# Performance work log

Measured on AMD Instinct MI355X. Metric: run time of the kernel, lower is better.

## Reference

```python
"""Two-layer hybrid decoder trunk with parallel head groups (Hymba-style).

Each layer is one mixer sub-layer. The normalised residual stream is adaLN-modulated by a
per-sequence conditioning vector c. A single combined input projection feeds two parallel
head groups:
  * group A: RWKV-7 time mixing (8 heads x 64) with data-dependent vector decay and a
    generalised delta-rule state update;
  * group B: forgetting attention, FoX (8 heads x 64): causal softmax attention with a
    cumulative log-forget-gate bias, evaluated over 128-query blocks.
The projection also produces a SiLU gate path of the full mixing width (Mamba-style). Branch
outputs are concatenated over head groups, multiplied by the SiLU gate, and passed through a
single output projection. The residual update is DeepNorm post-LN:
  x <- LN(alpha * x + (1 + gate_c) * sublayer(x)).

Inputs:
  x : (BATCH, SEQ, D_MODEL) float32
  c : (BATCH, D_MODEL) float32
  per-layer parameters stacked on a leading DEPTH axis.
Output:
  (BATCH, SEQ, D_MODEL)
"""
import jax, jax.numpy as jnp
from jax import lax

D_MODEL = 1024
BATCH = 2
SEQ = 16384
DEPTH = 2

HEAD_DIM = 64
RWKV_WIDTH = D_MODEL // 2
FOX_WIDTH = D_MODEL - RWKV_WIDTH
MIX_WIDTH = RWKV_WIDTH + FOX_WIDTH
RWKV_HEADS = RWKV_WIDTH // HEAD_DIM
FOX_HEADS = FOX_WIDTH // HEAD_DIM
DECAY_LORA = 64
ICLR_LORA = 64
Q_BLOCK = 128
LN_EPS = 1e-5
GN_EPS = 64e-5
DEEPNORM_ALPHA = (2 * DEPTH) ** 0.25
DEEPNORM_BETA = (8 * DEPTH) ** -0.25

RW_R0 = 0
RW_K0 = RW_R0 + RWKV_WIDTH
RW_V0 = RW_K0 + RWKV_WIDTH
RW_WD0 = RW_V0 + RWKV_WIDTH
RW_AD0 = RW_WD0 + DECAY_LORA
RW_END = RW_AD0 + ICLR_LORA
FX_Q0 = RW_END
FX_K0 = FX_Q0 + FOX_WIDTH
FX_V0 = FX_K0 + FOX_WIDTH
FX_F0 = FX_V0 + FOX_WIDTH
FX_END = FX_F0 + FOX_HEADS
GATE0 = FX_END
P_TOTAL = GATE0 + MIX_WIDTH


def _layer_norm(x, g, b, eps=LN_EPS):
    x32 = x.astype(jnp.float32)
    mu = jnp.mean(x32, axis=-1, keepdims=True)
    var = jnp.mean(jnp.square(x32 - mu), axis=-1, keepdims=True)
    return ((x32 - mu) * lax.rsqrt(var + eps)).astype(x.dtype) * g + b


def _rwkv7_scan(r, decay, k, v, kk, kka):
    """RWKV-7 recurrence. All inputs (B, T, H, N) float32.
    S_t = S_{t-1} diag(w_t) - (S_{t-1} kk_t)(kk_t*a_t)^T + v_t k_t^T ;  y_t = S_t r_t
    S: (B, H, N_v, N_k)."""
    B, T, H, N = r.shape

    def step(S, inp):
        r_t, w_t, k_t, v_t, kk_t, b_t = inp
        sa = jnp.einsum('bhvk,bhk->bhv', S, kk_t)
        S = (S * w_t[:, :, None, :]
             - sa[..., None] * b_t[:, :, None, :]
             + v_t[..., None] * k_t[:, :, None, :])
        y = jnp.einsum('bhvk,bhk->bhv', S, r_t)
        return S, y

    S0 = jnp.zeros((B, H, N, N), jnp.float32)
    xs = (jnp.moveaxis(r, 1, 0), jnp.moveaxis(decay, 1, 0), jnp.moveaxis(k, 1, 0),
          jnp.moveaxis(v, 1, 0), jnp.moveaxis(kk, 1, 0), jnp.moveaxis(kka, 1, 0))
    _, ys = lax.scan(step, S0, xs)
    return jnp.moveaxis(ys, 0, 1)


def _fox_attention(q, k, v, log_f):
    """Forgetting attention. q,k,v: (B, T, H, D); log_f: (B, T, H) float32.
    logit[t,s] = q_t.k_s/sqrt(D) + sum_{s<j<=t} log f_j, causal; swept in Q_BLOCK query blocks."""
    B, T, H, D = q.shape
    qh = q.transpose(0, 2, 1, 3)
    kh = k.transpose(0, 2, 1, 3)
    vh = v.transpose(0, 2, 1, 3)
    cum = jnp.cumsum(log_f, axis=1).transpose(0, 2, 1)
    key_pos = jnp.arange(T)
    scale = D ** -0.5

    def block(i):
        start = i * Q_BLOCK
        qb = lax.dynamic_slice_in_dim(qh, start, Q_BLOCK, axis=2)
        cb = lax.dynamic_slice_in_dim(cum, start, Q_BLOCK, axis=2)
        s = (jnp.einsum('bhqd,bhkd->bhqk', qb, kh).astype(jnp.float32) * scale
             + cb[..., None] - cum[:, :, None, :])
        q_pos = start + jnp.arange(Q_BLOCK)
        s = jnp.where(q_pos[:, None] >= key_pos[None, :], s, -jnp.inf)
        p = jax.nn.softmax(s, axis=-1)
        return jnp.einsum('bhqk,bhkd->bhqd', p.astype(vh.dtype), vh)

    out = lax.map(block, jnp.arange(T // Q_BLOCK))
    return out.transpose(1, 0, 3, 2, 4).reshape(B, T, H * D)


def _hybrid_layer(x, c, w_ada, b_ada, w_in, rwkv_mix, w0, w_up, a0, a_up, k_k, k_a, r_k,
                  gn_g, gn_b, fox_bf, w_out, ln_g, ln_b):
    B, T, _ = x.shape
    mod = c @ w_ada + b_ada
    shift, scale, gate = jnp.split(mod, 3, axis=-1)
    h = x * (1.0 + scale[:, None, :]) + shift[:, None, :]

    proj = h @ w_in

    rw = proj[..., :RW_END]
    rw_prev = jnp.pad(rw, ((0, 0), (1, 0), (0, 0)))[:, :-1]
    rw = rw + (rw_prev - rw) * rwkv_mix
    hs = (B, T, RWKV_HEADS, HEAD_DIM)
    r = rw[..., RW_R0:RW_K0].astype(jnp.float32)
    k = rw[..., RW_K0:RW_V0].astype(jnp.float32)
    v = rw[..., RW_V0:RW_WD0].astype(jnp.float32)
    w_low = rw[..., RW_WD0:RW_AD0].astype(jnp.float32)
    a_low = rw[..., RW_AD0:RW_END].astype(jnp.float32)
    w_log = -jax.nn.softplus(-(w0 + jnp.tanh(w_low) @ w_up)) - 0.5
    decay = jnp.exp(-jnp.exp(w_log))
    a = jax.nn.sigmoid(a0 + a_low @ a_up)
    kk = (k * k_k).reshape(hs)
    kk = kk / jnp.maximum(jnp.sqrt(jnp.sum(kk * kk, axis=-1, keepdims=True)), 1e-12)
    k = k * (1.0 + (a - 1.0) * k_a)
    r_h, k_h, v_h, a_h = r.reshape(hs), k.reshape(hs), v.reshape(hs), a.reshape(hs)
    y_a = _rwkv7_scan(r_h, decay.reshape(hs), k_h, v_h, kk, kk * a_h)
    mu = jnp.mean(y_a, axis=-1, keepdims=True)
    var = jnp.mean(jnp.square(y_a - mu), axis=-1, keepdims=True)
    y_a = ((y_a - mu) * lax.rsqrt(var + GN_EPS)).reshape(B, T, RWKV_WIDTH) * gn_g + gn_b
    bonus = jnp.sum(r_h * k_h * r_k.reshape(RWKV_HEADS, HEAD_DIM), axis=-1, keepdims=True) * v_h
    y_a = (y_a + bonus.reshape(B, T, RWKV_WIDTH)).astype(x.dtype)

    fs = (B, T, FOX_HEADS, HEAD_DIM)
    q_f = proj[..., FX_Q0:FX_K0].reshape(fs)
    k_f = proj[..., FX_K0:FX_V0].reshape(fs)
    v_f = proj[..., FX_V0:FX_F0].reshape(fs)
    log_f = jax.nn.log_sigmoid(proj[..., FX_F0:FX_END].astype(jnp.float32) + fox_bf)
    y_b = _fox_attention(q_f, k_f, v_f, log_f).astype(x.dtype)

    g_path = jax.nn.silu(proj[..., GATE0:P_TOTAL])
    y = jnp.concatenate([y_a, y_b], axis=-1) * g_path
    out = y @ w_out

    return _layer_norm(DEEPNORM_ALPHA * x + (1.0 + gate[:, None, :]) * out, ln_g, ln_b)


def setup_inputs(seed: int = 0) -> dict:
    key = jax.random.key(seed)
    ks = jax.random.split(key, 24)
    f32 = jnp.float32
    nrm = lambda k, shape, s: (jax.random.normal(k, shape, f32) * s)

    x = jax.random.normal(ks[0], (BATCH, SEQ, D_MODEL), f32)
    c = jax.random.normal(ks[1], (BATCH, D_MODEL), f32)
    emb_ln_g = 1.0 + nrm(ks[2], (D_MODEL,), 0.02)
    emb_ln_b = nrm(ks[3], (D_MODEL,), 0.02)

    w_ada = nrm(ks[4], (DEPTH, D_MODEL, 3 * D_MODEL), 0.1 * D_MODEL ** -0.5)
    b_ada = nrm(ks[5], (DEPTH, 3 * D_MODEL), 0.01)
    col_scale = (jnp.ones((P_TOTAL,), f32)
                 .at[RW_V0:RW_WD0].set(DEEPNORM_BETA)
                 .at[FX_V0:FX_F0].set(DEEPNORM_BETA))
    w_in = nrm(ks[6], (DEPTH, D_MODEL, P_TOTAL), D_MODEL ** -0.5) * col_scale
    rwkv_mix = jax.random.uniform(ks[7], (DEPTH, RW_END), f32)
    w0 = jax.random.uniform(ks[8], (DEPTH, RWKV_WIDTH), f32, -6.0, -1.0)
    w_up = nrm(ks[9], (DEPTH, DECAY_LORA, RWKV_WIDTH), 0.1 * DECAY_LORA ** -0.5)
    a0 = nrm(ks[10], (DEPTH, RWKV_WIDTH), 0.1)
    a_up = nrm(ks[11], (DEPTH, ICLR_LORA, RWKV_WIDTH), 0.1 * ICLR_LORA ** -0.5)
    k_k = 0.85 + nrm(ks[12], (DEPTH, RWKV_WIDTH), 0.02)
    k_a = 1.0 + nrm(ks[13], (DEPTH, RWKV_WIDTH), 0.02)
    r_k = nrm(ks[14], (DEPTH, RWKV_WIDTH), 0.1)
    gn_g = 1.0 + nrm(ks[15], (DEPTH, RWKV_WIDTH), 0.02)
    gn_b = nrm(ks[16], (DEPTH, RWKV_WIDTH), 0.02)
    fox_bf = 3.0 + nrm(ks[17], (DEPTH, FOX_HEADS), 0.5)
    w_out = nrm(ks[18], (DEPTH, MIX_WIDTH, D_MODEL), MIX_WIDTH ** -0.5) * DEEPNORM_BETA
    ln_g = 1.0 + nrm(ks[19], (DEPTH, D_MODEL), 0.02)
    ln_b = nrm(ks[20], (DEPTH, D_MODEL), 0.02)
    return {"x": x, "c": c, "emb_ln_g": emb_ln_g, "emb_ln_b": emb_ln_b,
            "w_ada": w_ada, "b_ada": b_ada, "w_in": w_in, "rwkv_mix": rwkv_mix,
            "w0": w0, "w_up": w_up, "a0": a0, "a_up": a_up, "k_k": k_k, "k_a": k_a,
            "r_k": r_k, "gn_g": gn_g, "gn_b": gn_b, "fox_bf": fox_bf, "w_out": w_out,
            "ln_g": ln_g, "ln_b": ln_b}


def reference(x, c, emb_ln_g, emb_ln_b, w_ada, b_ada, w_in, rwkv_mix, w0, w_up, a0, a_up,
              k_k, k_a, r_k, gn_g, gn_b, fox_bf, w_out, ln_g, ln_b):
    h = _layer_norm(x, emb_ln_g, emb_ln_b)
    for l in range(DEPTH):
        h = _hybrid_layer(h, c, w_ada[l], b_ada[l], w_in[l], rwkv_mix[l], w0[l], w_up[l],
                          a0[l], a_up[l], k_k[l], k_a[l], r_k[l], gn_g[l], gn_b[l],
                          fox_bf[l], w_out[l], ln_g[l], ln_b[l])
    return h
```

## Files before the change

### kernel.hip

```cpp
#include <hip/hip_runtime.h>
#include <cstdio>
#include <cstdint>
namespace pg8 {
#define PG8_LAS __attribute__((address_space(3)))
typedef unsigned short bf16_t;
typedef short bf16x8 __attribute__((ext_vector_type(8)));
typedef float f32x4 __attribute__((ext_vector_type(4)));
typedef unsigned u32x4 __attribute__((ext_vector_type(4)));
constexpr int BM = 256, BK = 64, HALF = 128, HTB = HALF * BK * 2  , STAGE_BYTES = 8 * HTB, NXCD = 8, WGM = 8;

__host__ __device__ __forceinline__ int lds_byte(int r, int c) { const int st = (r >> 4) * 2 + (c >> 5), rr = r & 15, cc = c & 31, ob = rr * 64 + cc * 2; return st * 1024 + (ob ^ (((ob >> 9) & 1) << 5)); }
__host__ __device__ __forceinline__ void stage_rc(int b, int& R, int& C) { const int st = b / 1024, sb = b % 1024, swz = sb ^ (((sb >> 9) & 1) << 5); R = (st >> 1) * 16 + swz / 64; C = (st & 1) * 32 + (swz % 64) / 2; }
__host__ __device__ __forceinline__ int perm32(int rho) { const int n = rho >> 4, i = rho & 15; return 8 * (i >> 2) + 4 * n + (i & 3); }

struct Unit { int pm, pn; };
struct Gemm { const bf16_t* A; const bf16_t* Bt; int M, N, K; };

struct StaticOrder {
    int nM, nN, nwg, G, c;
    __host__ __device__ void init(int M, int N, int G_, int c_) { nM = M / BM; nN = N / BM; nwg = nM * nN; G = G_; c = c_; }
    __host__ __device__ bool next(int i, Unit& u) const {
        const long L = (long)i * G + c; if (L >= nwg) return false;
        int wgid = (int)L; { const int q = nwg / NXCD, r = nwg % NXCD, xcd = wgid % NXCD, off = wgid / NXCD; wgid = (xcd < r ? xcd * (q + 1) : r * (q + 1) + (xcd - r) * q) + off; }
        const int nig = WGM * nN, gid = wgid / nig, fm = gid * WGM, gsz = (nM - fm) < WGM ? (nM - fm) : WGM;
// ... 133 lines not shown
        if constexpr (ALIGN_EPI) { if (wr == 0) PG8_BAR; }
        if constexpr (!Epi::AFTER_DRAIN) { E(acc, cur, wr, wc, fr, fq); S.done(cur); }
        if (!has_next) break;
#pragma unroll
        for (int a = 0; a < 2; ++a)
#pragma unroll
            for (int b = 0; b < 2; ++b)
#pragma unroll
                for (int m = 0; m < 4; ++m)
#pragma unroll
                    for (int n = 0; n < 2; ++n) acc[a][b][m][n] = (f32x4){0.f, 0.f, 0.f, 0.f};
        cur = nxt; cA = nA; cB = nB; ++ui;
        if constexpr (ALIGN_EPI) { if (wr == 1) PG8_BAR; }
    }
    PG8_WAIT_V(0);
    if constexpr (!ALIGN_EPI) { if (wr == 0) PG8_BAR; }
    PG8_BAR;
    if constexpr (Epi::AFTER_DRAIN) { E.fused(acc, cur, wr, wc, fr, fq, lds, wid, lane); S.done(cur); }
#undef PG8_SA
#undef PG8_SB
#undef PG8_STAGE
#undef PG8_LDA
#undef PG8_LDB
#undef PG8_MMA
#undef PG8_WAIT_V
#undef PG8_WAIT_L
#undef PG8_BAR
#undef PG8_SCHED
}
}
#include <hip/hip_cooperative_groups.h>
namespace cg = cooperative_groups;
#define LAS __attribute__((address_space(3)))
typedef unsigned short bf16;
typedef float f32x4 __attribute__((ext_vector_type(4)));
typedef float f32x2 __attribute__((ext_vector_type(2)));
typedef float f32x16 __attribute__((ext_vector_type(16)));
typedef short bf16x8 __attribute__((ext_vector_type(8)));
typedef short s16x4 __attribute__((ext_vector_type(4)));
typedef unsigned u32x4 __attribute__((ext_vector_type(4)));
typedef unsigned u32x2 __attribute__((ext_vector_type(2)));
typedef __bf16 bf16x2_t __attribute__((ext_vector_type(2)));

constexpr int BATCH = 2, T = 16384, D = 1024, M = BATCH * T, DEPTH = 2;
constexpr int NPROJ = 4352, NSRC = 4232;
constexpr int LDA = 1280, LDV = 512, LDB = 2560;
constexpr float LN_EPS = 1e-5f, GN_EPS = 64e-5f;
constexpr float DN_ALPHA = 1.41421356237f;
constexpr float C2 = 0.125f * 1.4426950408889634f;
constexpr float L2E = 1.4426950408889634f;
constexpr size_t MiB = 1u << 20;
constexpr size_t WS_CTL = 0, CTL_ZERO_BYTES = 1 * MiB;
constexpr size_t WS_WIN = 2 * MiB, WS_WOUT = 20 * MiB, WS_CUM = 24 * MiB, WS_SCS = 25 * MiB, WS_SCN = 30 * MiB;
constexpr size_t WS_XN = WS_SCN, WS_YM = WS_SCN;
constexpr size_t WS_CSUM = 29 * MiB + 512 * 1024;
constexpr size_t WS_LORA = 29 * MiB;
constexpr size_t WS_PA = 190 * MiB, WS_YA = WS_PA, WS_PV = 270 * MiB, WS_PB = 302 * MiB, WS_VS = 462 * MiB, WS_FS = 494 * MiB, WS_SI = 502 * MiB, WS_END = 506 * MiB;
constexpr int CW_QUEUE = 64;
constexpr int CW_KMAX = 1024;
constexpr int CW_MOD = 16384;
constexpr int LDS_BYTES = 147456;
#ifndef PROBE_REP
#define PROBE_REP 0
#endif

__device__ __forceinline__ unsigned f2bf(float f) { unsigned u = __builtin_bit_cast(unsigned, f); return (u + 0x7fffu + ((u >> 16) & 1u)) >> 16; }
__device__ __forceinline__ unsigned pk2(float lo, float hi) { return f2bf(lo) | (f2bf(hi) << 16); }
__device__ __forceinline__ float bf2f(unsigned short v) { return __uint_as_float(((unsigned)v) << 16); }
__device__ __forceinline__ float bflo(unsigned w) { return __uint_as_float(w << 16); }
__device__ __forceinline__ float bfhi(unsigned w) { return __uint_as_float(w & 0xffff0000u); }
__device__ __forceinline__ unsigned cvtpk(float lo, float hi) { f32x2 v = {lo, hi}; bf16x2_t b = __builtin_convertvector(v, bf16x2_t); return __builtin_bit_cast(unsigned, b); }
__device__ __forceinline__ float row16_sum(float x) {
    x += __uint_as_float(__builtin_amdgcn_update_dpp(0, __float_as_uint(x), 0xB1, 0xF, 0xF, true));
    x += __uint_as_float(__builtin_amdgcn_update_dpp(0, __float_as_uint(x), 0x4E, 0xF, 0xF, true));
    x += __uint_as_float(__builtin_amdgcn_update_dpp(0, __float_as_uint(x), 0x141, 0xF, 0xF, true));
    x += __uint_as_float(__builtin_amdgcn_update_dpp(0, __float_as_uint(x), 0x140, 0xF, 0xF, true));
    return x;
}
__device__ __forceinline__ float wave_sum(float v) { v = row16_sum(v); v += __shfl_xor(v, 16); v += __shfl_xor(v, 32); return v; }
__device__ __forceinline__ float fast_sigmoid(float x) { return 1.f / (1.f + __expf(-x)); }

struct Args { const float* in[21]; float* out; unsigned char* ws; };

struct EpiProj {
    static constexpr bool PERM = true, AFTER_DRAIN = false;
    bf16 *PA, *PVb, *PB;
    __device__ __forceinline__ void operator()(const pg8::f32x4 (&acc)[2][2][4][2], const pg8::Unit& u, int wr, int wc, int fr, int fq) const {
        const int row0 = u.pm * 256 + wr * 64 + fr; const int pn = u.pn;
        bf16* base; int ldc, colt; float sc = 1.f; bool act = false;
        if (pn < 4) { base = PA; ldc = LDA; colt = pn * 256; }
        else if (pn < 6) { base = PVb; ldc = LDV; colt = (pn - 4) * 256; }
        else if (pn == 6) { base = PA; ldc = LDA; colt = 1024; }
        else { base = PB; ldc = LDB; colt = (pn - 7) * 256; if (pn < 9) sc = C2; if (pn >= 13) act = true; }
        const int col0 = colt + wc * 32 + 8 * fq;
#pragma unroll
        for (int ai = 0; ai < 2; ++ai)
#pragma unroll
            for (int m = 0; m < 4; ++m) { bf16* rowp = base + (size_t)(row0 + ai * 128 + m * 16) * ldc + col0;
#pragma unroll
                for (int bj = 0; bj < 2; ++bj) { pg8::f32x4 v0 = acc[ai][bj][m][0], v1 = acc[ai][bj][m][1];
                    if (act) {
#pragma unroll
                        for (int e = 0; e < 4; ++e) { v0[e] = v0[e] * fast_sigmoid(v0[e]); v1[e] = v1[e] * fast_sigmoid(v1[e]); } }
                    v0 = v0 * sc; v1 = v1 * sc; u32x4 w; w.x = cvtpk(v0[0], v0[1]); w.y = cvtpk(v0[2], v0[3]); w.z = cvtpk(v1[0], v1[1]); w.w = cvtpk(v1[2], v1[3]);
                    *(u32x4*)(rowp + bj * 128) = w; } }
    }
};
struct EpiOut {
    static constexpr bool PERM = false, AFTER_DRAIN = false;
    float* hz; const float* modl;
// ... 207 lines not shown
                for (int u = 0; u < 3; ++u) { const int m = mg - 1 + u;
                    if (u > 0 || tg > 0) { rr_[u] = *(const u32x2*)(PA + (size_t)m * LDA + c4); rk_[u] = *(const u32x2*)(PA + (size_t)m * LDA + 512 + c4); rv_[u] = *(const u32x2*)(PV + (size_t)m * LDV + c4); }
                    else { rr_[u] = (u32x2){0u, 0u}; rk_[u] = rr_[u]; rv_[u] = rr_[u]; } }
                f32x4 fr[3], fk[3], fv[3];
#pragma unroll
                for (int u = 0; u < 3; ++u) { UNP4(fr[u], rr_[u]); UNP4(fk[u], rk_[u]); UNP4(fv[u], rv_[u]); }
                f32x4 r4[2], kkr[2], kp[2], vv[2], av[2], omw[2]; float red[8];
#pragma unroll
                for (int u = 0; u < 2; ++u) {
                    r4[u] = fr[u + 1] + (fr[u] - fr[u + 1]) * mix_r; const f32x4 k4 = fk[u + 1] + (fk[u] - fk[u + 1]) * mix_k; vv[u] = fv[u + 1] + (fv[u] - fv[u + 1]) * mix_v;
                    const u32x2 cw = *(const LAS u32x2*)(CL + (tl0 + u) * 1024 + c4), ca = *(const LAS u32x2*)(CL + (tl0 + u) * 1024 + 512 + c4);
                    f32x4 wl, al; UNP4(wl, cw); UNP4(al, ca); wl = wl + w0c; al = al + a0c;
#pragma unroll
                    for (int e = 0; e < 4; ++e) { const float z = -wl[e]; const float sp = fmaxf(z, 0.f) + __logf(1.f + __expf(-fabsf(z)));
                        const float ee = __expf(-sp - 0.5f); omw[u][e] = 1.f - __expf(-ee); av[u][e] = fast_sigmoid(al[e]); }
                    kkr[u] = k4 * kkc; kp[u] = k4 * ((av[u] - 1.0f) * kac + 1.0f);
                    const f32x4 q0 = kkr[u] * kkr[u], q1 = kkr[u] * av[u] * r4[u], q2 = kp[u] * r4[u], q3 = r4[u] * kp[u] * rkc;
                    red[u] = (q0[0] + q0[1]) + (q0[2] + q0[3]); red[2 + u] = (q1[0] + q1[1]) + (q1[2] + q1[3]); red[4 + u] = (q2[0] + q2[1]) + (q2[2] + q2[3]); red[6 + u] = (q3[0] + q3[1]) + (q3[2] + q3[3]);
                }
#pragma unroll
                for (int i = 0; i < 8; ++i) red[i] = row16_sum(red[i]);
#pragma unroll
                for (int u = 0; u < 2; ++u) {
                    const float inv = 1.f / fmaxf(sqrtf(red[u]), 1e-12f);
                    const f32x4 kk = kkr[u] * inv, bbv = kk * av[u], wr = (1.0f - omw[u]) * r4[u];
                    const int bhq = b * 8 + hq;
                    bf16* rec = SCN + ((size_t)bhq * T + tg + u) * 320 + (c4 & 63);
                    *(u32x2*)(rec) = (u32x2){pk2(kk[0], kk[1]), pk2(kk[2], kk[3])}; *(u32x2*)(rec + 64) = (u32x2){pk2(wr[0], wr[1]), pk2(wr[2], wr[3])};
                    *(u32x2*)(rec + 128) = (u32x2){pk2(omw[u][0], omw[u][1]), pk2(omw[u][2], omw[u][3])}; *(u32x2*)(rec + 192) = (u32x2){pk2(bbv[0], bbv[1]), pk2(bbv[2], bbv[3])};
                    *(u32x2*)(rec + 256) = (u32x2){pk2(kp[u][0], kp[u][1]), pk2(kp[u][2], kp[u][3])};
                    *(u32x2*)(VS + (size_t)(mg + u) * 512 + c4) = (u32x2){pk2(vv[u][0], vv[u][1]), pk2(vv[u][2], vv[u][3])};
                    if ((lane & 15) == 0) { f32x4 sc = {red[2 + u] * inv, red[4 + u], red[6 + u], 0.f}; *(f32x4*)(SCS + ((size_t)bhq * T + tg + u) * 4) = sc; }
                }
            }
#undef UNP4
            __syncthreads();
        }
        { const int tkn = tid >> 3, hd = tid & 7; ((float*)(a.ws + WS_CUM))[(size_t)(b * 8 + hd) * T + t0 + tkn] = lfL[hd * 64 + tkn]; }
    }
    __syncthreads();
}

__device__ __forceinline__ float dppf(float x, const int ctrl_sel) {
    unsigned u = __float_as_uint(x), r;
    if (ctrl_sel == 0) r = __builtin_amdgcn_update_dpp(0, u, 0xB1, 0xF, 0xF, true);
    else if (ctrl_sel == 1) r = __builtin_amdgcn_update_dpp(0, u, 0x4E, 0xF, 0xF, true);
    else r = __builtin_amdgcn_update_dpp(0, u, 0x141, 0xF, 0xF, true);
    return __uint_as_float(r);
}
__device__ __forceinline__ float red8(float x) { x += dppf(x, 0); x += dppf(x, 1); x += dppf(x, 2); return x; }
constexpr int SC_CH = 32, SC_STEP = 1024, SC_BUF = SC_CH * SC_STEP, SC_VOFF = 2 * SC_BUF, SC_SOFF = SC_VOFF + 2 * SC_CH * 64 * 4, SC_ROWB = SC_SOFF + 2 * SC_CH * 16;
constexpr int NSEG = 16, SEGLEN = T / NSEG;
typedef float f32x4m __attribute__((ext_vector_type(4)));
template <bool PASSC> __device__ __forceinline__ void scan_task(const Args& a, LAS unsigned char* lds, int bh, int seg, int tid, int lane, int wave, unsigned* cntp) {
    const int b = bh >> 3, h = bh & 7;
    const int t0 = seg * SEGLEN;
    const bf16* SCN = (const bf16*)(a.ws + WS_SCN) + ((size_t)bh * T + t0) * 320;
    const float* SCS = (const float*)(a.ws + WS_SCS) + ((size_t)bh * T + t0) * 4;
    const bf16* VS = (const bf16*)(a.ws + WS_VS) + ((size_t)b * T + t0) * 512 + h * 64;
    float* YA = (float*)(a.ws + WS_YA) + ((size_t)b * T + t0) * 512 + h * 64;
    float* FSb = (float*)(a.ws + WS_FS) + (size_t)bh * NSEG * 128 * 64;
    constexpr int NCH = SEGLEN / SC_CH;
    const int n16 = lane & 15, g = lane >> 4;
    const bool ident = !PASSC && wave >= 4;
    const bool active = PASSC ? (wave < 4) : true;
    const int row = 16 * (wave & 3) + n16;
    f32x4 Sf[4];
#pragma unroll
    for (int i = 0; i < 4; ++i) Sf[i] = (f32x4){0.f, 0.f, 0.f, 0.f};
    __syncthreads();
    if constexpr (PASSC) {
        if (active && seg > 0) { const float* SIp = (const float*)(a.ws + WS_SI) + ((size_t)(bh * NSEG + seg) * 64 + row) * 64 + 4 * g;
#pragma unroll
            for (int t4 = 0; t4 < 4; ++t4) Sf[t4] = *(const f32x4*)(SIp + 16 * t4); }
    } else if (ident) {
#pragma unroll
        for (int i = 0; i < 4; ++i)
#pragma unroll
            for (int e = 0; e < 4; ++e) Sf[i][e] = (16 * i + 4 * g + e == row) ? 1.f : 0.f;
    }
    u32x4 mreg[2], breg, kreg; u32x4 vreg = {0u, 0u, 0u, 0u}; f32x4 sreg;
    auto gload = [&](int c) {
        const u32x4* src = (const u32x4*)(SCN + (size_t)c * SC_CH * 320);
        { const int st = tid / 24, q = tid - st * 24; mreg[0] = src[st * 40 + q]; }
        if (tid < 256) { const int jj = 512 + tid, st = jj / 24, q = jj - st * 24; mreg[1] = src[st * 40 + q];
            const int s2 = tid >> 3, e8 = tid & 7; breg = src[s2 * 40 + 24 + e8]; kreg = src[s2 * 40 + 32 + e8]; }
        if (tid < 256) vreg = *(const u32x4*)(VS + (size_t)(c * SC_CH + (tid >> 3)) * 512 + (tid & 7) * 8);
        else if (tid < 288) sreg = *(const f32x4*)(SCS + (size_t)(c * SC_CH + (tid - 256)) * 4);
    };
    auto lwrite = [&](int c) {
        LAS unsigned char* bp = lds + (c & 1) * SC_BUF;
#pragma unroll
        for (int i = 0; i < 2; ++i) { const int jj = tid + 512 * i;
            if (jj < 768) { const int st = jj / 24, q = jj - st * 24, arr = q >> 3, e8 = q & 7; const u32x4 w = mreg[i];
                LAS unsigned char* d = bp + st * SC_STEP;
                if (arr < 2) { *(LAS u32x4*)(d + 256 + arr * 128 + e8 * 16) = w; }
                else { f32x4 lo, hi;
                    lo[0] = bflo(w.x); lo[1] = bfhi(w.x); lo[2] = bflo(w.y); lo[3] = bfhi(w.y); hi[0] = bflo(w.z); hi[1] = bfhi(w.z); hi[2] = bflo(w.w); hi[3] = bfhi(w.w);
                    lo = 1.0f - lo; hi = 1.0f - hi;
                    LAS f32x4* df = (LAS f32x4*)(d + e8 * 32); df[0] = lo; df[1] = hi; } } }
        if (tid < 256) { const int s2 = tid >> 3, e8 = tid & 7; LAS u32x4* d = (LAS u32x4*)(bp + s2 * SC_STEP + 512 + e8 * 64);
            const unsigned bw[4] = {breg.x, breg.y, breg.z, breg.w}, kw[4] = {kreg.x, kreg.y, kreg.z, kreg.w};
#pragma unroll
            for (int pq = 0; pq < 4; ++pq) { const unsigned blo = bw[pq] & 0xffffu, bhi = bw[pq] >> 16, klo = kw[pq] & 0xffffu, khi = kw[pq] >> 16;
                u32x4 o; o.x = klo | (blo << 16); o.y = blo; o.z = khi | (bhi << 16); o.w = bhi; d[pq] = o; } }
        if (tid < 256) { const u32x4 w = vreg; f32x4 lo, hi;
            lo[0] = bflo(w.x); lo[1] = bfhi(w.x); lo[2] = bflo(w.y); lo[3] = bfhi(w.y); hi[0] = bflo(w.z); hi[1] = bfhi(w.z); hi[2] = bflo(w.w); hi[3] = bfhi(w.w);
            LAS f32x4* d = (LAS f32x4*)(lds + SC_VOFF + (c & 1) * (SC_CH * 64 * 4) + tid * 32); d[0] = lo; d[1] = hi; }
        else if (tid < 288) { *(LAS f32x4*)(lds + SC_SOFF + (c & 1) * (SC_CH * 16) + (tid - 256) * 16) = sreg; }
    };
    gload(0); lwrite(0); gload(1);
    __syncthreads();
    LAS float* ybuf = (LAS float*)(lds + SC_ROWB + 16384);
    auto yflush = [&](int c) { const f32x4 yv = *(const LAS f32x4*)(ybuf + (c & 1) * (SC_CH * 64) + tid * 4);
        *(f32x4*)(YA + (size_t)(c * SC_CH + (tid >> 4)) * 512 + (tid & 15) * 4) = yv; };
    for (int c = 0; c < NCH; ++c) {
        if constexpr (PASSC) { if (c > 0) yflush(c - 1); }
        if (c + 1 < NCH) lwrite(c + 1);
        if (c + 2 < NCH) gload(c + 2);
        if (active) {
            const LAS unsigned char* bp = lds + (c & 1) * SC_BUF;
            const LAS float* vb = (const LAS float*)(lds + SC_VOFF + (c & 1) * (SC_CH * 64 * 4)) + row;
            const LAS float* sb = (const LAS float*)(lds + SC_SOFF + (c & 1) * (SC_CH * 16));
#define SC_DECL(X) u32x2 X##a0, X##a1, X##a2, X##a3, X##r0, X##r1, X##r2, X##r3; float X##v; f32x2 X##s
#define SC_LD(X, sidx) do { const LAS unsigned char* p_ = bp + (sidx) * SC_STEP + 256 + g * 8; \
                X##a0 = *(const LAS u32x2*)(p_); X##a1 = *(const LAS u32x2*)(p_ + 32); X##a2 = *(const LAS u32x2*)(p_ + 64); X##a3 = *(const LAS u32x2*)(p_ + 96); \
                if constexpr (PASSC) { X##r0 = *(const LAS u32x2*)(p_ + 128); X##r1 = *(const LAS u32x2*)(p_ + 160); X##r2 = *(const LAS u32x2*)(p_ + 192); X##r3 = *(const LAS u32x2*)(p_ + 224); X##s = *(const LAS f32x2*)(sb + (sidx) * 4); } \
                X##v = ident ? 0.f : vb[(sidx) * 64]; } while (0)
#define SC_STEPM(X, Y, sidx, ldnext) do { const LAS unsigned char* p_ = bp + (sidx) * SC_STEP; \
                const f32x4 w0_ = *(const LAS f32x4*)(p_ + g * 16), w1_ = *(const LAS f32x4*)(p_ + 64 + g * 16), w2_ = *(const LAS f32x4*)(p_ + 128 + g * 16), w3_ = *(const LAS f32x4*)(p_ + 192 + g * 16); \
                const s16x4 f0_ = *(const LAS s16x4*)(p_ + 512 + n16 * 8), f1_ = *(const LAS s16x4*)(p_ + 640 + n16 * 8), f2_ = *(const LAS s16x4*)(p_ + 768 + n16 * 8), f3_ = *(const LAS s16x4*)(p_ + 896 + n16 * 8); \
                if (ldnext) SC_LD(Y, (sidx) + 1); \
                u32x4 sb0, sb1; \
                sb0.x = cvtpk(Sf[0][0], Sf[0][1]); sb0.y = cvtpk(Sf[0][2], Sf[0][3]); sb0.z = cvtpk(Sf[1][0], Sf[1][1]); sb0.w = cvtpk(Sf[1][2], Sf[1][3]); \
                sb1.x = cvtpk(Sf[2][0], Sf[2][1]); sb1.y = cvtpk(Sf[2][2], Sf[2][3]); sb1.z = cvtpk(Sf[3][0], Sf[3][1]); sb1.w = cvtpk(Sf[3][2], Sf[3][3]); \
                const bf16x8 B0 = __builtin_bit_cast(bf16x8, sb0), B1 = __builtin_bit_cast(bf16x8, sb1); \
                const bf16x8 A0 = __builtin_bit_cast(bf16x8, (u32x4){X##a0.x, X##a0.y, X##a1.x, X##a1.y}), A1 = __builtin_bit_cast(bf16x8, (u32x4){X##a2.x, X##a2.y, X##a3.x, X##a3.y}); \
                const f32x4m z4 = {0.f, 0.f, 0.f, 0.f}; f32x4m accy0 = z4, accy1 = z4; \
                const f32x4m acc0 = __builtin_amdgcn_mfma_f32_16x16x32_bf16(A0, B0, z4, 0, 0, 0); \
                const f32x4m acc1 = __builtin_amdgcn_mfma_f32_16x16x32_bf16(A1, B1, z4, 0, 0, 0); \
                if constexpr (PASSC) { const bf16x8 R0 = __builtin_bit_cast(bf16x8, (u32x4){X##r0.x, X##r0.y, X##r1.x, X##r1.y}); accy0 = __builtin_amdgcn_mfma_f32_16x16x32_bf16(R0, B0, z4, 0, 0, 0); \
                    const bf16x8 R1 = __builtin_bit_cast(bf16x8, (u32x4){X##r2.x, X##r2.y, X##r3.x, X##r3.y}); accy1 = __builtin_amdgcn_mfma_f32_16x16x32_bf16(R1, B1, z4, 0, 0, 0); } \
                const f32x4 c0_ = Sf[0] * w0_, c1_ = Sf[1] * w1_, c2_ = Sf[2] * w2_, c3_ = Sf[3] * w3_; \
                const float sa = acc0[0] + acc1[0]; \
                u32x2 bu; bu.x = (__float_as_uint(X##v) >> 16) | (cvtpk(0.f, -sa) & 0xffff0000u); bu.y = 0u; \
                if (g != 0) { bu.x = 0u; bu.y = 0u; } \
                const s16x4 Bu = __builtin_bit_cast(s16x4, bu); \
                Sf[0] = __builtin_amdgcn_mfma_f32_16x16x16bf16_1k(f0_, Bu, c0_, 0, 0, 0); Sf[1] = __builtin_amdgcn_mfma_f32_16x16x16bf16_1k(f1_, Bu, c1_, 0, 0, 0); \
                Sf[2] = __builtin_amdgcn_mfma_f32_16x16x16bf16_1k(f2_, Bu, c2_, 0, 0, 0); Sf[3] = __builtin_amdgcn_mfma_f32_16x16x16bf16_1k(f3_, Bu, c3_, 0, 0, 0); \
                if constexpr (PASSC) { const float y = (accy0[0] + accy1[0]) - sa * X##s.x + X##v * X##s.y; ybuf[(c & 1) * (SC_CH * 64) + (sidx) * 64 + row] = y; } } while (0)
            SC_DECL(oA); SC_DECL(oB);
            SC_LD(oA, 0);
#pragma unroll 1
            for (int s = 0; s < SC_CH; s += 2) {
                SC_STEPM(oA, oB, s, true);
                __builtin_amdgcn_sched_barrier(0);
                SC_STEPM(oB, oA, s + 1, (s + 2 < SC_CH));
                __builtin_amdgcn_sched_barrier(0);
            }
#undef SC_DECL
#undef SC_LD
#undef SC_STEPM
        }
        __syncthreads();
    }
    if constexpr (PASSC) yflush(NCH - 1);
    if constexpr (!PASSC) { float* fp = FSb + ((size_t)seg * 128 + (ident ? 64 : 0) + row) * 64 + 4 * g;
#pragma unroll
        for (int t4 = 0; t4 < 4; ++t4) *(f32x4*)(fp + 16 * t4) = Sf[t4];
        volatile LAS unsigned* lastf = (volatile LAS unsigned*)(lds + 140064);
        __threadfence();
        __syncthreads();
        if (tid == 0) lastf[0] = atomicAdd(cntp, 1u);
        __syncthreads();
        if (lastf[0] == (unsigned)(NSEG - 2)) {
            __threadfence();
            LAS float* rowb = (LAS float*)(lds + SC_ROWB);
            LAS float* pbuf = (LAS float*)lds;
            float* SIb = (float*)(a.ws + WS_SI) + (size_t)bh * NSEG * 64 * 64;
            const int crow_ = tid >> 3, kq = (tid & 7) * 8;
            f32x4 c0 = {0.f, 0.f, 0.f, 0.f}, c1 = c0, pr0, pr1;
            { const float* Pk = FSb + ((size_t)0 * 128 + 64 + crow_) * 64 + kq; pr0 = __builtin_nontemporal_load((const f32x4*)Pk); pr1 = __builtin_nontemporal_load((const f32x4*)(Pk + 4)); }
            for (int k = 0; k < NSEG - 1; ++k) {
                const float* Uk = FSb + ((size_t)k * 128 + crow_) * 64 + kq;
                f32x4 a0 = __builtin_nontemporal_load((const f32x4*)Uk), a1 = __builtin_nontemporal_load((const f32x4*)(Uk + 4));
                *(LAS f32x4*)(rowb + crow_ * 64 + kq) = c0; *(LAS f32x4*)(rowb + crow_ * 64 + kq + 4) = c1;
                *(LAS f32x4*)(pbuf + crow_ * 64 + kq) = pr0; *(LAS f32x4*)(pbuf + crow_ * 64 + kq + 4) = pr1;
                __syncthreads();
                if (k + 2 < NSEG) { const float* Pn = FSb + ((size_t)(k + 1) * 128 + 64 + crow_) * 64 + kq; pr0 = __builtin_nontemporal_load((const f32x4*)Pn); pr1 = __builtin_nontemporal_load((const f32x4*)(Pn + 4)); }
                if (k > 0) {
#pragma unroll 4
                    for (int jj = 0; jj < 64; ++jj) { const float sj = rowb[crow_ * 64 + jj]; a0 += *(const LAS f32x4*)(pbuf + jj * 64 + kq) * sj; a1 += *(const LAS f32x4*)(pbuf + jj * 64 + kq + 4) * sj; } }
                c0 = a0; c1 = a1;
                float* sp_ = SIb + ((size_t)(k + 1) * 64 + crow_) * 64 + kq; *(f32x4*)sp_ = c0; *(f32x4*)(sp_ + 4) = c1;
                __syncthreads();
            }
        }
    }
}

typedef short v4i16_t __attribute__((ext_vector_type(4)));
__device__ __forceinline__ s16x4 vtr(const LAS unsigned char* p) { return __builtin_bit_cast(s16x4, __builtin_amdgcn_ds_read_tr16_b64_v4i16((LAS v4i16_t*)p)); }
constexpr int AT_KS = 0, AT_VS = 9216, AT_BIAS = 18432, AT_WSF = 18688, AT_FLAG = 19712, AT_TASK = 140000;
__device__ __forceinline__ void attn_unit(const Args& a, LAS unsigned char* lds, int l, int bh, int qb, int tid, int lane, int wid) {
    const int b = bh >> 3, h = bh & 7, r32 = lane & 31, hi = lane >> 5;
    const int q0 = qb * 256;
    bf16* PB = (bf16*)(a.ws + WS_PB);
    const float* cumh = (const float*)(a.ws + WS_CUM) + (size_t)bh * T;
    const float kmax = ((const float*)(a.ws + WS_CTL))[CW_KMAX + 16 * l + bh];
    const size_t rowbase = (size_t)b * T;
    const bf16* Qp = PB + (rowbase + q0 + wid * 32 + r32) * LDB + h * 64;
    bf16x8 qr[4]; float qs = 0.f;
#pragma unroll
    for (int d0 = 0; d0 < 4; ++d0) { const u32x4 w = *(const u32x4*)(Qp + d0 * 16 + hi * 8); qr[d0] = __builtin_bit_cast(bf16x8, w);
        qs += bflo(w.x) * bflo(w.x) + bfhi(w.x) * bfhi(w.x) + bflo(w.y) * bflo(w.y) + bfhi(w.y) * bfhi(w.y) + bflo(w.z) * bflo(w.z) + bfhi(w.z) * bfhi(w.z) + bflo(w.w) * bflo(w.w) + bfhi(w.w) * bfhi(w.w); }
    qs += __shfl_xor(qs, 32);
    const float qbound = sqrtf(qs) * kmax * 1.01f + 0.01f;
    LAS float* offL = (LAS float*)(lds + 20480);
    { __syncthreads();
// ... 35 lines not shown
            for (int d0 = 0; d0 < 4; ++d0) {
                const bf16x8 k0 = *(const LAS bf16x8*)(Ks + r32 * 144 + d0 * 32 + hi * 16);
                const bf16x8 k1 = *(const LAS bf16x8*)(Ks + (32 + r32) * 144 + d0 * 32 + hi * 16);
                p0 = __builtin_amdgcn_mfma_f32_32x32x16_bf16(k0, qr[d0], p0, 0, 0, 0);
                p1 = __builtin_amdgcn_mfma_f32_32x32x16_bf16(k1, qr[d0], p1, 0, 0, 0); }
#pragma unroll
            for (int g = 0; g < 4; ++g) { const f32x4 b0 = *(const LAS f32x4*)(biasL + 8 * g + 4 * hi), b1 = *(const LAS f32x4*)(biasL + 32 + 8 * g + 4 * hi);
#pragma unroll
                for (int e = 0; e < 4; ++e) { p0[4 * g + e] += b0[e]; p1[4 * g + e] += b1[e]; } }
            if (64 * j + 63 > q0 + 32 * wid) {
#pragma unroll
                for (int r = 0; r < 16; ++r) { const int kv = 64 * j + crow(r, hi); if (kv > qrow) p0[r] = -INFINITY; if (kv + 32 > qrow) p1[r] = -INFINITY; } }
            float mx = fmaxf(p0[0], p1[0]);
#pragma unroll
            for (int r = 1; r < 16; ++r) mx = fmaxf(mx, fmaxf(p0[r], p1[r]));
            mx = fmaxf(mx, __shfl_xor(mx, 32));
            const float mnew = fmaxf(m, mx); const float f = __builtin_amdgcn_exp2f(m - mnew); m = mnew;
            float rs = 0.f;
#pragma unroll
            for (int r = 0; r < 16; ++r) { p0[r] = __builtin_amdgcn_exp2f(p0[r] - mnew); p1[r] = __builtin_amdgcn_exp2f(p1[r] - mnew); rs += p0[r] + p1[r]; }
            lsum = lsum * f + rs;
            if (__any(f != 1.f)) {
                if (hi == 0) wsf[r32] = f;
                asm volatile("s_waitcnt lgkmcnt(0)" ::: "memory");
#pragma unroll
                for (int r = 0; r < 16; ++r) { const float fr = wsf[crow(r, hi)]; o0[r] *= fr; o1[r] *= fr; }
            }
            u32x4 pw[4];
            pw[0] = (u32x4){cvtpk(p0[0], p0[1]), cvtpk(p0[2], p0[3]), cvtpk(p0[4], p0[5]), cvtpk(p0[6], p0[7])};
            pw[1] = (u32x4){cvtpk(p0[8], p0[9]), cvtpk(p0[10], p0[11]), cvtpk(p0[12], p0[13]), cvtpk(p0[14], p0[15])};
            pw[2] = (u32x4){cvtpk(p1[0], p1[1]), cvtpk(p1[2], p1[3]), cvtpk(p1[4], p1[5]), cvtpk(p1[6], p1[7])};
            pw[3] = (u32x4){cvtpk(p1[8], p1[9]), cvtpk(p1[10], p1[11]), cvtpk(p1[12], p1[13]), cvtpk(p1[14], p1[15])};
#pragma unroll
            for (int s = 0; s < 4; ++s) { const int kvb = 16 * (s & 1) + 32 * (s >> 1);
                const LAS unsigned char* va = Vs + (kvb + 4 * hi + q4) * 144 + (16 * blk + 4 * p4) * 2;
                const s16x4 l0 = vtr(va), h0 = vtr(va + 8 * 144), l1 = vtr(va + 64), h1 = vtr(va + 8 * 144 + 64);
                const bf16x8 vf0 = {l0[0], l0[1], l0[2], l0[3], h0[0], h0[1], h0[2], h0[3]}, vf1 = {l1[0], l1[1], l1[2], l1[3], h1[0], h1[1], h1[2], h1[3]};
                const bf16x8 pa = __builtin_bit_cast(bf16x8, pw[s]);
                o0 = __builtin_amdgcn_mfma_f32_32x32x16_bf16(pa, vf0, o0, 0, 0, 0);
                o1 = __builtin_amdgcn_mfma_f32_32x32x16_bf16(pa, vf1, o1, 0, 0, 0); }
        }
        if (j == 0) break;
        const bool need = (qbound + bnx_cur > m - 40.f);
        if (tid == 0) flag[(it + 1) % 3] = 0u;
        if (__any(need) && lane == 0) flag[it % 3] = 1u;
        __syncthreads();
        const unsigned cont = flag[it % 3];
        if (!cont) break;
        --j; ++it;
    }
    lsum += __shfl_xor(lsum, 32);
    if (hi == 0) wsf[r32] = 1.f / lsum;
    asm volatile("s_waitcnt lgkmcnt(0)" ::: "memory");
    bf16* Ow = (bf16*)(a.ws + WS_PV) + (rowbase + q0 + wid * 32) * LDV + h * 64 + r32;
#pragma unroll
    for (int r = 0; r < 16; ++r) { const float inv = wsf[crow(r, hi)]; bf16* op = Ow + (size_t)crow(r, hi) * LDV;
        op[0] = (bf16)f2bf(o0[r] * inv); op[32] = (bf16)f2bf(o1[r] * inv); }
    __syncthreads();
}
__device__ __forceinline__ void p3a_phase(const Args& a, LAS unsigned char* lds, int l, int tid, int lane, int wave) {
    unsigned* ctr = (unsigned*)(a.ws + WS_CTL) + CW_QUEUE + 64 * l;
    volatile LAS unsigned* task = (volatile LAS unsigned*)(lds + AT_TASK);
    for (;;) {
        __syncthreads();
        if (tid == 0) task[0] = atomicAdd(ctr, 1u);
        __syncthreads();
        const unsigned tk = task[0];
        if (tk >= 240u + 1024u) break;
        int t2 = tid; asm volatile("" : "+v"(t2)); const int lane2 = t2 & 63;
        if (tk < 240u) { scan_task<false>(a, lds, (int)(tk / 15u), (int)(tk % 15u), t2, lane2, wave, (unsigned*)(a.ws + WS_CTL) + CW_QUEUE + 2048 + 64 * l + (tk / 15u)); }
        else { const unsigned u = tk - 240u; attn_unit(a, lds, l, (int)(u & 15), 63 - (int)(u >> 4), t2, lane2, wave); }
    }
}
__device__ __forceinline__ void p3b_phase(const Args& a, LAS unsigned char* lds, int l, int tid, int lane, int wave) {
    unsigned* ctr = (unsigned*)(a.ws + WS_CTL) + CW_QUEUE + 512 + 64 * l;
    volatile LAS unsigned* task = (volatile LAS unsigned*)(lds + AT_TASK);
    for (;;) {
        __syncthreads();
        if (tid == 0) task[0] = atomicAdd(ctr, 1u);
        __syncthreads();
        const unsigned tk = task[0];
        if (tk >= 256u) break;
        scan_task<true>(a, lds, (int)(tk >> 4), (int)(tk & 15), tid, lane, wave, nullptr);
    }
}

__device__ __forceinline__ float red16m(float x) {
    x += __uint_as_float(__builtin_amdgcn_update_dpp(0, __float_as_uint(x), 0xB1, 0xF, 0xF, true));
    x += __uint_as_float(__builtin_amdgcn_update_dpp(0, __float_as_uint(x), 0x4E, 0xF, 0xF, true));
    x += __uint_as_float(__builtin_amdgcn_update_dpp(0, __float_as_uint(x), 0x141, 0xF, 0xF, true));
    x += __uint_as_float(__builtin_amdgcn_update_dpp(0, __float_as_uint(x), 0x140, 0xF, 0xF, true));
    return x;
}
__device__ __forceinline__ void merge_phase(const Args& a, int l, int tid, int lane, int wave, int G) {
    const float* YA = (const float*)(a.ws + WS_YA); const bf16* VS = (const bf16*)(a.ws + WS_VS); const bf16* PB = (const bf16*)(a.ws + WS_PB);
    const bf16* PVo = (const bf16*)(a.ws + WS_PV);
    const float* SCS = (const float*)(a.ws + WS_SCS); bf16* YM = (bf16*)(a.ws + WS_YM);
    const int hd = 4 * (wave & 1) + (lane >> 4), c0 = hd * 64 + 4 * (lane & 15), tsub = wave >> 1;
    const f32x4 gg = *(const f32x4*)(a.in[15] + l * 512 + c0), gb = *(const f32x4*)(a.in[16] + l * 512 + c0);
    constexpr int MT = 4;
    for (int mb = blockIdx.x * (4 * MT); mb < M; mb += G * (4 * MT)) {
        f32x4 ya[MT]; u32x2 vv[MT], g1[MT], g2[MT], yb[MT]; float rkr[MT], mean[MT], var[MT];
#pragma unroll
        for (int u = 0; u < MT; ++u) { const int m = mb + 4 * u + tsub; const int b = m >= T ? 1 : 0, t = m - b * T;
            ya[u] = *(const f32x4*)(YA + (size_t)m * 512 + c0); vv[u] = *(const u32x2*)(VS + (size_t)m * 512 + c0);
            g1[u] = *(const u32x2*)(PB + (size_t)m * LDB + 1536 + c0); g2[u] = *(const u32x2*)(PB + (size_t)m * LDB + 2048 + c0);
            yb[u] = *(const u32x2*)(PVo + (size_t)m * LDV + c0);
            rkr[u] = SCS[((size_t)(b * 8 + hd) * T + t) * 4 + 2]; }
#pragma unroll
        for (int u = 0; u < MT; ++u) mean[u] = red16m((ya[u][0] + ya[u][1]) + (ya[u][2] + ya[u][3])) * (1.f / 64.f);
#pragma unroll
        for (int u = 0; u < MT; ++u) { const f32x4 d = ya[u] - mean[u]; var[u] = red16m((d[0] * d[0] + d[1] * d[1]) + (d[2] * d[2] + d[3] * d[3])) * (1.f / 64.f); }
#pragma unroll
        for (int u = 0; u < MT; ++u) { const int m = mb + 4 * u + tsub; const float rs = rsqrtf(var[u] + GN_EPS);
            f32x4 v4 = {bflo(vv[u].x), bfhi(vv[u].x), bflo(vv[u].y), bfhi(vv[u].y)};
            f32x4 ga = {bflo(g1[u].x), bfhi(g1[u].x), bflo(g1[u].y), bfhi(g1[u].y)}, gbv = {bflo(g2[u].x), bfhi(g2[u].x), bflo(g2[u].y), bfhi(g2[u].y)};
            f32x4 y2 = {bflo(yb[u].x), bfhi(yb[u].x), bflo(yb[u].y), bfhi(yb[u].y)};
            const f32x4 yn = ((ya[u] - mean[u]) * rs * gg + gb + v4 * rkr[u]) * ga; const f32x4 yo = y2 * gbv;
            u32x2 o1 = {pk2(yn[0], yn[1]), pk2(yn[2], yn[3])}, o2 = {pk2(yo[0], yo[1]), pk2(yo[2], yo[3])};
            *(u32x2*)(YM + (size_t)m * D + c0) = o1; *(u32x2*)(YM + (size_t)m * D + 512 + c0) = o2; }
    }
}

#ifndef N_LAUNCH_MODE
#define N_LAUNCH_MODE 1
#endif
template <int MASK, bool COOP> __device__ __forceinline__ void run_phases(const Args& a, LAS unsigned char* lds, int l0, int l1) {
    const int G = gridDim.x;
#define LAUNDER() int tid = threadIdx.x; asm volatile("" : "+v"(tid)); const int lane = tid & 63, wave = __builtin_amdgcn_readfirstlane(tid >> 6); (void)lane; (void)wave
    float* hbuf = a.out;
    const float* mod = (const float*)(a.ws + WS_CTL) + CW_MOD;
    bf16* XN = (bf16*)(a.ws + WS_XN);
#define GSYNC() do { if constexpr (COOP) cg::this_grid().sync(); } while (0)
    if constexpr (MASK & 1) { LAUNDER(); p0a(a, lds, tid, lane, wave, G); GSYNC(); }
    if constexpr (MASK & 2) { LAUNDER(); ln_rows(a.in[0], a.in[2], a.in[3], hbuf, XN, mod, lane, wave, G); GSYNC(); }
#pragma unroll 1
    for (int l = l0; l < l1; ++l) {
        for (int rep = 0; rep < ((PROBE_REP & 4) ? 2 : 1); ++rep)
        if constexpr (MASK & 4) { pg8::Gemm g{XN, (const bf16*)(a.ws + WS_WIN) + (size_t)l * NPROJ * 1024, M, NPROJ, 1024}; pg8::StaticOrder S; S.init(M, NPROJ, G, (int)blockIdx.x);
          EpiProj E{(bf16*)(a.ws + WS_PA), (bf16*)(a.ws + WS_PV), (bf16*)(a.ws + WS_PB)};
          pg8::gemm_phase<EpiProj, pg8::StaticOrder, true, true>(lds, g, S, E); GSYNC(); }
        for (int rep = 0; rep < ((PROBE_REP & 8) ? 2 : 1); ++rep)
        if constexpr (MASK & 8) { LAUNDER(); prep_phase(a, lds, l, tid, lane, wave, G); GSYNC(); }
        if constexpr (MASK & 16) { { LAUNDER(); p3a_phase(a, lds, l, tid, lane, wave); } GSYNC(); { LAUNDER(); p3b_phase(a, lds, l, tid, lane, wave); } GSYNC(); }
        for (int rep = 0; rep < ((PROBE_REP & 32) ? 2 : 1); ++rep)
        if constexpr (MASK & 32) { LAUNDER(); merge_phase(a, l, tid, lane, wave, G); GSYNC(); }
        if constexpr (MASK & 64) { pg8::Gemm g{(const bf16*)(a.ws + WS_YM), (const bf16*)(a.ws + WS_WOUT) + (size_t)l * 1024 * 1024, M, D, D}; pg8::StaticOrder S; S.init(M, D, G, (int)blockIdx.x);
          EpiOut E{hbuf, mod + l * 2 * 3072};
          pg8::gemm_phase<EpiOut, pg8::StaticOrder, true, true>(lds, g, S, E); GSYNC(); }
        if constexpr (MASK & 128) { LAUNDER(); ln_rows(hbuf, a.in[19] + l * D, a.in[20] + l * D, hbuf, XN, (l + 1 < DEPTH) ? mod + (l + 1) * 2 * 3072 : nullptr, lane, wave, G);
          if (l + 1 < l1) GSYNC(); }
    }
#undef GSYNC
#undef LAUNDER
}
#ifndef FMASK
#define FMASK 0xFF
#endif
#if N_LAUNCH_MODE == 1
__global__ void __launch_bounds__(512, 2) hymba_fwd(Args a) {
    extern __shared__ __attribute__((aligned(16))) unsigned char lds_raw[];
    run_phases<FMASK, true>(a, (LAS unsigned char*)lds_raw, 0, DEPTH);
}
#else
template <int MASK> __global__ void __launch_bounds__(512, 2) hymba_phase(Args a, int l) {
    extern __shared__ __attribute__((aligned(16))) unsigned char lds_raw[];
    run_phases<MASK, false>(a, (LAS unsigned char*)lds_raw, l, l + 1);
}
template <int MASK> static void launch_phase(const Args& a, int l, hipStream_t stream) {
    static bool attr = false;
    if (!attr) { (void)hipFuncSetAttribute((const void*)hymba_phase<MASK>, hipFuncAttributeMaxDynamicSharedMemorySize, LDS_BYTES); attr = true; }
    hipLaunchKernelGGL(hymba_phase<MASK>, dim3(256), dim3(512), LDS_BYTES, stream, a, l);
}
#endif

extern "C" void kernel_launch(void* const* d_in, const int* in_sizes, int n_in, void* d_out, int out_size, void* d_ws, size_t ws_size, hipStream_t stream) {
    if (n_in != 21 || ws_size < WS_END) { fprintf(stderr, "kernel_launch: unexpected n_in %d / ws %zu\n", n_in, ws_size); return; }
    (void)hipMemsetAsync((char*)d_ws + WS_CTL, 0, CTL_ZERO_BYTES, stream);
    Args a{};
    for (int i = 0; i < 21; ++i) a.in[i] = (const float*)d_in[i];
    a.out = (float*)d_out; a.ws = (unsigned char*)d_ws;
#if N_LAUNCH_MODE == 1
    static int grid = 0;
    if (grid == 0) {
        int dev = 0, cus = 0, per_cu = 0;
        (void)hipGetDevice(&dev); (void)hipDeviceGetAttribute(&cus, hipDeviceAttributeMultiprocessorCount, dev);
        (void)hipFuncSetAttribute((const void*)hymba_fwd, hipFuncAttributeMaxDynamicSharedMemorySize, LDS_BYTES);
        (void)hipOccupancyMaxActiveBlocksPerMultiprocessor(&per_cu, (const void*)hymba_fwd, 512, LDS_BYTES);
        if (per_cu < 1) per_cu = 1;
        (void)hipGetLastError();
        grid = cus * per_cu;
    }
    void* args[] = {&a};
    hipError_t e = hipLaunchCooperativeKernel((const void*)hymba_fwd, dim3(grid), dim3(512), args, LDS_BYTES, stream);
    if (e != hipSuccess) fprintf(stderr, "cooperative launch failed: %s (grid %d)\n", hipGetErrorString(e), grid);
#else
    launch_phase<1>(a, 0, stream); launch_phase<2>(a, 0, stream);
    for (int l = 0; l < DEPTH; ++l) { launch_phase<4>(a, l, stream); launch_phase<8>(a, l, stream); launch_phase<16>(a, l, stream); launch_phase<32>(a, l, stream); launch_phase<64>(a, l, stream); launch_phase<128>(a, l, stream); }
#endif
// ... 2 lines not shown
```

Baseline: 3.154 ms.

## Fuse merge phase into RWKV scan and attention epilogues, drop grid sync

Removes the standalone merge phase. The RWKV scan's idle waves now apply the group norm, the r·k bonus and the SiLU gate to each chunk's output and write bf16 straight into the YM buffer. The FoX attention epilogue multiplies by the gate and writes into YM as well. This saves one grid-wide sync and one full read/write pass over the fp32 YA and PV intermediates per layer. It adds work to the scan loop and the attention tail, and YM now aliases the PA/YA region.

```diff
diff --git a/kernel.hip b/kernel.hip
--- a/kernel.hip
+++ b/kernel.hip
@@ -209,10 +209,10 @@
 constexpr size_t MiB = 1u << 20;
 constexpr size_t WS_CTL = 0, CTL_ZERO_BYTES = 1 * MiB;
 constexpr size_t WS_WIN = 2 * MiB, WS_WOUT = 20 * MiB, WS_CUM = 24 * MiB, WS_SCS = 25 * MiB, WS_SCN = 30 * MiB;
-constexpr size_t WS_XN = WS_SCN, WS_YM = WS_SCN;
+constexpr size_t WS_XN = WS_SCN;
 constexpr size_t WS_CSUM = 29 * MiB + 512 * 1024;
 constexpr size_t WS_LORA = 29 * MiB;
-constexpr size_t WS_PA = 190 * MiB, WS_YA = WS_PA, WS_PV = 270 * MiB, WS_PB = 302 * MiB, WS_VS = 462 * MiB, WS_FS = 494 * MiB, WS_SI = 502 * MiB, WS_END = 506 * MiB;
+constexpr size_t WS_PA = 190 * MiB, WS_YA = WS_PA, WS_YM = WS_PA  , WS_PV = 270 * MiB, WS_PB = 302 * MiB, WS_VS = 462 * MiB, WS_FS = 494 * MiB, WS_SI = 502 * MiB, WS_END = 506 * MiB;
 constexpr int CW_QUEUE = 64;
 constexpr int CW_KMAX = 1024;
 constexpr int CW_MOD = 16384;
@@ -526,7 +526,7 @@
 constexpr int SC_CH = 32, SC_STEP = 1024, SC_BUF = SC_CH * SC_STEP, SC_VOFF = 2 * SC_BUF, SC_SOFF = SC_VOFF + 2 * SC_CH * 64 * 4, SC_ROWB = SC_SOFF + 2 * SC_CH * 16;
 constexpr int NSEG = 16, SEGLEN = T / NSEG;
 typedef float f32x4m __attribute__((ext_vector_type(4)));
-template <bool PASSC> __device__ __forceinline__ void scan_task(const Args& a, LAS unsigned char* lds, int bh, int seg, int tid, int lane, int wave, unsigned* cntp) {
+template <bool PASSC> __device__ __forceinline__ void scan_task(const Args& a, LAS unsigned char* lds, int bh, int seg, int tid, int lane, int wave, unsigned* cntp, int lq_l) {
     const int b = bh >> 3, h = bh & 7;
     const int t0 = seg * SEGLEN;
     const bf16* SCN = (const bf16*)(a.ws + WS_SCN) + ((size_t)bh * T + t0) * 320;
@@ -586,12 +586,38 @@
     gload(0); lwrite(0); gload(1);
     __syncthreads();
     LAS float* ybuf = (LAS float*)(lds + SC_ROWB + 16384);
-    auto yflush = [&](int c) { const f32x4 yv = *(const LAS f32x4*)(ybuf + (c & 1) * (SC_CH * 64) + tid * 4);
-        *(f32x4*)(YA + (size_t)(c * SC_CH + (tid >> 4)) * 512 + (tid & 15) * 4) = yv; };
+    const int lt_ = tid - 256, ms = (lt_ >> 3) & 31, mr8 = (lt_ & 7) * 8;
+    f32x4 gng0 = {}, gng1 = {}, gnb0 = {}, gnb1 = {};
+    if constexpr (PASSC) { if (wave >= 4) { const float* gp = a.in[15] + lq_l * 512 + h * 64 + mr8; const float* bp2 = a.in[16] + lq_l * 512 + h * 64 + mr8;
+        gng0 = *(const f32x4*)gp; gng1 = *(const f32x4*)(gp + 4); gnb0 = *(const f32x4*)bp2; gnb1 = *(const f32x4*)(bp2 + 4); } }
+    auto ymerge = [&](int cc) {
+        const LAS float* yp = ybuf + (cc & 1) * (SC_CH * 64) + ms * 64 + mr8;
+        const f32x4 y0 = *(const LAS f32x4*)yp, y1 = *(const LAS f32x4*)(yp + 4);
+        const size_t m = (size_t)b * T + t0 + cc * SC_CH + ms;
+        const u32x4 vv = *(const u32x4*)((const bf16*)(a.ws + WS_VS) + m * 512 + h * 64 + mr8);
+        const u32x4 gg = *(const u32x4*)((const bf16*)(a.ws + WS_PB) + m * LDB + 1536 + h * 64 + mr8);
+        const float rkr = SCS[(size_t)(cc * SC_CH + ms) * 4 + 2];
+        float sm = (y0[0] + y0[1]) + (y0[2] + y0[3]) + (y1[0] + y1[1]) + (y1[2] + y1[3]);
+        sm += __uint_as_float(__builtin_amdgcn_update_dpp(0, __float_as_uint(sm), 0xB1, 0xF, 0xF, true));
+        sm += __uint_as_float(__builtin_amdgcn_update_dpp(0, __float_as_uint(sm), 0x4E, 0xF, 0xF, true));
+        sm += __uint_as_float(__builtin_amdgcn_update_dpp(0, __float_as_uint(sm), 0x141, 0xF, 0xF, true));
+        const float mean = sm * (1.f / 64.f);
+        const f32x4 d0 = y0 - mean, d1 = y1 - mean;
+        float sv = (d0[0] * d0[0] + d0[1] * d0[1]) + (d0[2] * d0[2] + d0[3] * d0[3]) + (d1[0] * d1[0] + d1[1] * d1[1]) + (d1[2] * d1[2] + d1[3] * d1[3]);
+        sv += __uint_as_float(__builtin_amdgcn_update_dpp(0, __float_as_uint(sv), 0xB1, 0xF, 0xF, true));
+        sv += __uint_as_float(__builtin_amdgcn_update_dpp(0, __float_as_uint(sv), 0x4E, 0xF, 0xF, true));
+        sv += __uint_as_float(__builtin_amdgcn_update_dpp(0, __float_as_uint(sv), 0x141, 0xF, 0xF, true));
+        const float rs = rsqrtf(sv * (1.f / 64.f) + GN_EPS);
+        const f32x4 v0 = {bflo(vv.x), bfhi(vv.x), bflo(vv.y), bfhi(vv.y)}, v1 = {bflo(vv.z), bfhi(vv.z), bflo(vv.w), bfhi(vv.w)};
+        const f32x4 g0 = {bflo(gg.x), bfhi(gg.x), bflo(gg.y), bfhi(gg.y)}, g1 = {bflo(gg.z), bfhi(gg.z), bflo(gg.w), bfhi(gg.w)};
+        const f32x4 o0 = (d0 * rs * gng0 + gnb0 + v0 * rkr) * g0, o1 = (d1 * rs * gng1 + gnb1 + v1 * rkr) * g1;
+        u32x4 ow; ow.x = pk2(o0[0], o0[1]); ow.y = pk2(o0[2], o0[3]); ow.z = pk2(o1[0], o1[1]); ow.w = pk2(o1[2], o1[3]);
+        *(u32x4*)((bf16*)(a.ws + WS_YM) + m * D + h * 64 + mr8) = ow;
+    };
     for (int c = 0; c < NCH; ++c) {
-        if constexpr (PASSC) { if (c > 0) yflush(c - 1); }
         if (c + 1 < NCH) lwrite(c + 1);
         if (c + 2 < NCH) gload(c + 2);
+        if constexpr (PASSC) { if (c > 0 && wave >= 4) ymerge(c - 1); }
         if (active) {
             const LAS unsigned char* bp = lds + (c & 1) * SC_BUF;
             const LAS float* vb = (const LAS float*)(lds + SC_VOFF + (c & 1) * (SC_CH * 64 * 4)) + row;
@@ -638,7 +664,7 @@
         }
         __syncthreads();
     }
-    if constexpr (PASSC) yflush(NCH - 1);
+    if constexpr (PASSC) { if (wave >= 4) ymerge(NCH - 1); }
     if constexpr (!PASSC) { float* fp = FSb + ((size_t)seg * 128 + (ident ? 64 : 0) + row) * 64 + 4 * g;
 #pragma unroll
         for (int t4 = 0; t4 < 4; ++t4) *(f32x4*)(fp + 16 * t4) = Sf[t4];
@@ -780,10 +806,11 @@
     lsum += __shfl_xor(lsum, 32);
     if (hi == 0) wsf[r32] = 1.f / lsum;
     asm volatile("s_waitcnt lgkmcnt(0)" ::: "memory");
-    bf16* Ow = (bf16*)(a.ws + WS_PV) + (rowbase + q0 + wid * 32) * LDV + h * 64 + r32;
-#pragma unroll
-    for (int r = 0; r < 16; ++r) { const float inv = wsf[crow(r, hi)]; bf16* op = Ow + (size_t)crow(r, hi) * LDV;
-        op[0] = (bf16)f2bf(o0[r] * inv); op[32] = (bf16)f2bf(o1[r] * inv); }
+    bf16* Ow = (bf16*)(a.ws + WS_YM) + (rowbase + q0 + wid * 32) * D + 512 + h * 64 + r32;
+    const bf16* Gw = PB + (rowbase + q0 + wid * 32) * LDB + 2048 + h * 64 + r32;
+#pragma unroll
+    for (int r = 0; r < 16; ++r) { const float inv = wsf[crow(r, hi)]; bf16* op = Ow + (size_t)crow(r, hi) * D; const bf16* gp = Gw + (size_t)crow(r, hi) * LDB;
+        op[0] = (bf16)f2bf(o0[r] * inv * bf2f(gp[0])); op[32] = (bf16)f2bf(o1[r] * inv * bf2f(gp[32])); }
     __syncthreads();
 }
 __device__ __forceinline__ void p3a_phase(const Args& a, LAS unsigned char* lds, int l, int tid, int lane, int wave) {
@@ -796,7 +823,7 @@
         const unsigned tk = task[0];
         if (tk >= 240u + 1024u) break;
         int t2 = tid; asm volatile("" : "+v"(t2)); const int lane2 = t2 & 63;
-        if (tk < 240u) { scan_task<false>(a, lds, (int)(tk / 15u), (int)(tk % 15u), t2, lane2, wave, (unsigned*)(a.ws + WS_CTL) + CW_QUEUE + 2048 + 64 * l + (tk / 15u)); }
+        if (tk < 240u) { scan_task<false>(a, lds, (int)(tk / 15u), (int)(tk % 15u), t2, lane2, wave, (unsigned*)(a.ws + WS_CTL) + CW_QUEUE + 2048 + 64 * l + (tk / 15u), l); }
         else { const unsigned u = tk - 240u; attn_unit(a, lds, l, (int)(u & 15), 63 - (int)(u >> 4), t2, lane2, wave); }
     }
 }
@@ -809,7 +836,7 @@
         __syncthreads();
         const unsigned tk = task[0];
         if (tk >= 256u) break;
-        scan_task<true>(a, lds, (int)(tk >> 4), (int)(tk & 15), tid, lane, wave, nullptr);
+        scan_task<true>(a, lds, (int)(tk >> 4), (int)(tk & 15), tid, lane, wave, nullptr, l);
     }
 }
 
@@ -871,8 +898,6 @@
         for (int rep = 0; rep < ((PROBE_REP & 8) ? 2 : 1); ++rep)
         if constexpr (MASK & 8) { LAUNDER(); prep_phase(a, lds, l, tid, lane, wave, G); GSYNC(); }
         if constexpr (MASK & 16) { { LAUNDER(); p3a_phase(a, lds, l, tid, lane, wave); } GSYNC(); { LAUNDER(); p3b_phase(a, lds, l, tid, lane, wave); } GSYNC(); }
-        for (int rep = 0; rep < ((PROBE_REP & 32) ? 2 : 1); ++rep)
-        if constexpr (MASK & 32) { LAUNDER(); merge_phase(a, l, tid, lane, wave, G); GSYNC(); }
         if constexpr (MASK & 64) { pg8::Gemm g{(const bf16*)(a.ws + WS_YM), (const bf16*)(a.ws + WS_WOUT) + (size_t)l * 1024 * 1024, M, D, D}; pg8::StaticOrder S; S.init(M, D, G, (int)blockIdx.x);
           EpiOut E{hbuf, mod + l * 2 * 3072};
           pg8::gemm_phase<EpiOut, pg8::StaticOrder, true, true>(lds, g, S, E); GSYNC(); }
```

Result: no change. 3.124 ms (-0.9%).
